# Optimization experiments

Hardware: AMD Instinct MI355X
Metric: run time of the kernel (lower is better)

Reference implementation:

```python
"""One inference step of a hybrid decoder layer stack (Hymba-style parallel head groups).

Each layer: RMSNorm -> single combined input projection whose columns are partitioned
between two parallel head groups reading the same normalised input:
  A) Griffin RG-LRU recurrent group (12 heads x 128): gelu gate branch * RG-LRU(conv4(x_a))
  B) short gated convolution group (8 channel groups x 128): B * conv3(C * v)
Each group output gets a per-head RMSNorm; the outputs are concatenated and sent through
ONE output projection, added to the residual. Then RMSNorm -> gated MLP whose gate branch
passes a causal depthwise width-3 convolution before GeLU (ConvFFN), residual add.
A final RMSNorm closes the trunk. 16 learned meta tokens are prepended to prompt sequences.

Inputs:
  x_prompt        (BATCH, SEQ, D_MODEL)
  x_sample        (DEC_BATCH, DEC_SEQ, D_MODEL)
  state_lru_h     (DEPTH, DEC_BATCH, D_A)              RG-LRU hidden state
  state_lru_conv  (DEPTH, DEC_BATCH, CONV_A-1, D_A)    last 3 pre-conv rows of RG-LRU branch
  state_sconv     (DEPTH, DEC_BATCH, CONV_B-1, D_B)    last 2 rows of C*v (short-conv input)
  state_ffn_conv  (DEPTH, DEC_BATCH, CONV_F-1, D_FF)   last 2 up-projected gate rows of ConvFFN
  meta_tokens     (N_META, D_MODEL)
  per-layer weights stacked on a leading DEPTH axis, g_final (D_MODEL,)

Output tuple:
  y_prompt            (BATCH, SEQ, D_MODEL)
  y_sample            (DEC_BATCH, DEC_SEQ, D_MODEL)
  new_p_lru_h         (DEPTH, BATCH, D_A)
  new_p_lru_conv      (DEPTH, BATCH, CONV_A-1, D_A)
  new_p_sconv         (DEPTH, BATCH, CONV_B-1, D_B)
  new_p_ffn_conv      (DEPTH, BATCH, CONV_F-1, D_FF)
  new_s_lru_h         (DEPTH, DEC_BATCH, D_A)
  new_s_lru_conv      (DEPTH, DEC_BATCH, CONV_A-1, D_A)
  new_s_sconv         (DEPTH, DEC_BATCH, CONV_B-1, D_B)
  new_s_ffn_conv      (DEPTH, DEC_BATCH, CONV_F-1, D_FF)
"""
import jax, jax.numpy as jnp
from jax import lax

D_MODEL = 2048
BATCH = 4
SEQ = 2048
DEPTH = 1
DEC_BATCH = 128
DEC_SEQ = 8

N_META = 16
D_A = 1536
LRU_BLOCK = 128
N_LRU_BLOCKS = D_A // LRU_BLOCK
CONV_A = 4
LRU_C = 8.0
D_B = 1024
N_SC_GROUPS = 8
CONV_B = 3
D_MIX = D_A + D_B
D_IN = 2 * D_A + 3 * D_B
D_FF = 3 * D_MODEL
CONV_F = 3
EPS = 1e-6


def rmsnorm(x, g):
    xf = x.astype(jnp.float32)
    ms = jnp.mean(xf * xf, axis=-1, keepdims=True)
    return (xf * lax.rsqrt(ms + EPS) * g.astype(jnp.float32)).astype(x.dtype)


def group_rmsnorm(y, g, n_groups):
    shp = y.shape
    yf = y.astype(jnp.float32).reshape(shp[:-1] + (n_groups, shp[-1] // n_groups))
    ms = jnp.mean(yf * yf, axis=-1, keepdims=True)
    yn = (yf * lax.rsqrt(ms + EPS)).reshape(shp)
    return (yn * g.astype(jnp.float32)).astype(y.dtype)


def causal_dwconv(x, buf, w):
    width = w.shape[0]
    t_len = x.shape[1]
    xp = jnp.concatenate([buf.astype(x.dtype), x], axis=1)
    w = w.astype(x.dtype)
    y = xp[:, 0:t_len] * w[0]
    for k in range(1, width):
        y = y + xp[:, k:k + t_len] * w[k]
    return y, xp[:, t_len:]


def rg_lru(x, h0, w_gate_a, b_gate_a, w_gate_x, b_gate_x, lam):
    bsz, t_len, _ = x.shape
    xf = x.astype(jnp.float32)
    xb = xf.reshape(bsz, t_len, N_LRU_BLOCKS, LRU_BLOCK)
    r = jax.nn.sigmoid(jnp.einsum("btnk,nkj->btnj", xb, w_gate_a.astype(jnp.float32)).reshape(bsz, t_len, D_A)
                       + b_gate_a.astype(jnp.float32))
    i = jax.nn.sigmoid(jnp.einsum("btnk,nkj->btnj", xb, w_gate_x.astype(jnp.float32)).reshape(bsz, t_len, D_A)
                       + b_gate_x.astype(jnp.float32))
    log_a = -LRU_C * r * jax.nn.softplus(-lam.astype(jnp.float32))
    a = jnp.exp(log_a)
    u = jnp.sqrt(-jnp.expm1(2.0 * log_a)) * (i * xf)

    def step(h, au):
        a_t, u_t = au
        h = a_t * h + u_t
        return h, h

    h_last, hs = lax.scan(step, h0.astype(jnp.float32),
                          (jnp.swapaxes(a, 0, 1), jnp.swapaxes(u, 0, 1)))
    return jnp.swapaxes(hs, 0, 1), h_last


def hybrid_layer(x, st_h, st_rconv, st_sconv, st_fconv,
                 g_mix, w_in, conv_a_w, conv_a_b, w_gate_a, b_gate_a, w_gate_x, b_gate_x,
                 lru_lambda, conv_b_w, g_out_a, g_out_b, w_o, g_ffn, w_up, conv_f_w,
                 conv_f_b, w_down):
    xn = rmsnorm(x, g_mix)
    z = jnp.einsum("btd,de->bte", xn, w_in)
    xa, ga, gb, gc, vb = jnp.split(z, [D_A, 2 * D_A, 2 * D_A + D_B, 2 * D_A + 2 * D_B], axis=-1)
    xa_c, new_rconv = causal_dwconv(xa, st_rconv, conv_a_w)
    xa_c = xa_c + conv_a_b
    hs, new_h = rg_lru(xa_c, st_h, w_gate_a, b_gate_a, w_gate_x, b_gate_x, lru_lambda)
    y_a = jax.nn.gelu(ga) * hs.astype(x.dtype)
    u = gc * vb
    uc, new_sconv = causal_dwconv(u, st_sconv, conv_b_w)
    y_b = gb * uc
    y_mix = jnp.concatenate([group_rmsnorm(y_a, g_out_a, N_LRU_BLOCKS),
                             group_rmsnorm(y_b, g_out_b, N_SC_GROUPS)], axis=-1)
    x = x + jnp.einsum("bte,ed->btd", y_mix, w_o)
    xn2 = rmsnorm(x, g_ffn)
    up = jnp.einsum("btd,df->btf", xn2, w_up)
    gate, val = jnp.split(up, [D_FF], axis=-1)
    gate_c, new_fconv = causal_dwconv(gate, st_fconv, conv_f_w)
    hid = jax.nn.gelu(gate_c + conv_f_b) * val
    x = x + jnp.einsum("btf,fd->btd", hid, w_down)
    return x, new_h, new_rconv, new_sconv, new_fconv


def setup_inputs(seed: int = 0) -> dict:
    key = jax.random.key(seed)
    ks = jax.random.split(key, 32)
    f32 = jnp.float32
    L = DEPTH

    def nrm(k, shape, scale):
        return jax.random.normal(k, shape, f32) * scale

    a0 = jax.random.uniform(ks[15], (L, D_A), f32, 0.9, 0.999)
    return {
        "x_prompt": nrm(ks[0], (BATCH, SEQ, D_MODEL), 1.0),
        "x_sample": nrm(ks[1], (DEC_BATCH, DEC_SEQ, D_MODEL), 1.0),
        "state_lru_h": nrm(ks[2], (L, DEC_BATCH, D_A), 0.5),
        "state_lru_conv": nrm(ks[3], (L, DEC_BATCH, CONV_A - 1, D_A), 1.0),
        "state_sconv": nrm(ks[4], (L, DEC_BATCH, CONV_B - 1, D_B), 1.0),
        "state_ffn_conv": nrm(ks[5], (L, DEC_BATCH, CONV_F - 1, D_FF), 1.0),
        "meta_tokens": nrm(ks[6], (N_META, D_MODEL), 1.0),
        "g_mix": 1.0 + nrm(ks[7], (L, D_MODEL), 0.02),
        "w_in": nrm(ks[8], (L, D_MODEL, D_IN), D_MODEL ** -0.5),
        "conv_a_w": nrm(ks[9], (L, CONV_A, D_A), CONV_A ** -0.5),
        "conv_a_b": nrm(ks[10], (L, D_A), 0.02),
        "w_gate_a": nrm(ks[11], (L, N_LRU_BLOCKS, LRU_BLOCK, LRU_BLOCK), LRU_BLOCK ** -0.5),
        "b_gate_a": nrm(ks[12], (L, D_A), 0.02),
        "w_gate_x": nrm(ks[13], (L, N_LRU_BLOCKS, LRU_BLOCK, LRU_BLOCK), LRU_BLOCK ** -0.5),
        "b_gate_x": nrm(ks[14], (L, D_A), 0.02),
        "lru_lambda": jnp.log(a0) - jnp.log1p(-a0),
        "conv_b_w": nrm(ks[16], (L, CONV_B, D_B), CONV_B ** -0.5),
        "g_out_a": 1.0 + nrm(ks[17], (L, D_A), 0.02),
        "g_out_b": 1.0 + nrm(ks[18], (L, D_B), 0.02),
        "w_o": nrm(ks[19], (L, D_MIX, D_MODEL), D_MIX ** -0.5),
        "g_ffn": 1.0 + nrm(ks[20], (L, D_MODEL), 0.02),
        "w_up": nrm(ks[21], (L, D_MODEL, 2 * D_FF), D_MODEL ** -0.5),
        "conv_f_w": nrm(ks[22], (L, CONV_F, D_FF), CONV_F ** -0.5),
        "conv_f_b": nrm(ks[23], (L, D_FF), 0.02),
        "w_down": nrm(ks[24], (L, D_FF, D_MODEL), D_FF ** -0.5),
        "g_final": 1.0 + nrm(ks[25], (D_MODEL,), 0.02),
    }


def reference(x_prompt, x_sample, state_lru_h, state_lru_conv, state_sconv, state_ffn_conv,
              meta_tokens, g_mix, w_in, conv_a_w, conv_a_b, w_gate_a, b_gate_a, w_gate_x,
              b_gate_x, lru_lambda, conv_b_w, g_out_a, g_out_b, w_o, g_ffn, w_up, conv_f_w,
              conv_f_b, w_down, g_final):
    dt = x_prompt.dtype
    meta = jnp.broadcast_to(meta_tokens.astype(dt)[None], (BATCH, N_META, D_MODEL))
    xp = jnp.concatenate([meta, x_prompt], axis=1)
    xs = x_sample
    zero_h = jnp.zeros((BATCH, D_A), jnp.float32)
    zero_rconv = jnp.zeros((BATCH, CONV_A - 1, D_A), dt)
    zero_sconv = jnp.zeros((BATCH, CONV_B - 1, D_B), dt)
    zero_fconv = jnp.zeros((BATCH, CONV_F - 1, D_FF), dt)

    p_h, p_rc, p_sc, p_fc = [], [], [], []
    s_h, s_rc, s_sc, s_fc = [], [], [], []
    for l in range(DEPTH):
        lw = (g_mix[l], w_in[l], conv_a_w[l], conv_a_b[l], w_gate_a[l], b_gate_a[l],
              w_gate_x[l], b_gate_x[l], lru_lambda[l], conv_b_w[l], g_out_a[l], g_out_b[l],
              w_o[l], g_ffn[l], w_up[l], conv_f_w[l], conv_f_b[l], w_down[l])
        xp, h1, rc1, sc1, fc1 = hybrid_layer(xp, zero_h, zero_rconv, zero_sconv, zero_fconv, *lw)
        xs, h2, rc2, sc2, fc2 = hybrid_layer(xs, state_lru_h[l], state_lru_conv[l],
                                             state_sconv[l], state_ffn_conv[l], *lw)
        p_h.append(h1); p_rc.append(rc1); p_sc.append(sc1); p_fc.append(fc1)
        s_h.append(h2); s_rc.append(rc2); s_sc.append(sc2); s_fc.append(fc2)

    y_prompt = rmsnorm(xp, g_final)[:, N_META:]
    y_sample = rmsnorm(xs, g_final)
    return (y_prompt, y_sample,
            jnp.stack(p_h), jnp.stack(p_rc), jnp.stack(p_sc), jnp.stack(p_fc),
            jnp.stack(s_h), jnp.stack(s_rc), jnp.stack(s_sc), jnp.stack(s_fc))
```

## Files before the change

### kernel.hip

```cpp
#include <hip/hip_runtime.h>
#include <cstdio>

#ifndef REP_MASK
#define REP_MASK 0x00
#endif
#ifndef MK_N_LAUNCHES
#define MK_N_LAUNCHES 1
#endif

#define LAS __attribute__((address_space(3)))
#define CAS __attribute__((address_space(4)))
typedef unsigned short bf16_t;
typedef short bf16x8 __attribute__((ext_vector_type(8)));
typedef float f32x4 __attribute__((ext_vector_type(4)));
typedef unsigned u32x4 __attribute__((ext_vector_type(4)));
typedef unsigned u32x2 __attribute__((ext_vector_type(2)));

constexpr int D = 2048, NMETA = 16, SEQ = 2048, TP = SEQ + NMETA, NB = 4, MPR = NB * TP;
constexpr int NS = 128, TS = 8, MSR = NS * TS, M = MPR + MSR;
constexpr int MP = 9472;
constexpr int DA = 1536, DB = 1024, DIN = 6144, DMIX = 2560, DFF = 6144, NH = 12;
constexpr float EPS = 1e-6f;
constexpr int NCH = 33;
constexpr size_t O_YP = 0, O_YS = O_YP + (size_t)NB * SEQ * D, O_PH = O_YS + (size_t)MSR * D, O_PRC = O_PH + NB * DA,
// ... 59 lines not shown
__device__ __forceinline__ float* y_row_ptr(float* out, int r) {
    if (r >= M) return nullptr;
    int is_s, seq, t; row_decode(r, is_s, seq, t);
    if (is_s) return out + O_YS + (size_t)(r - MPR) * D;
    return t < NMETA ? nullptr : out + O_YP + ((size_t)seq * SEQ + (t - NMETA)) * D;
}

namespace pg8 {
constexpr int BM = 256, BK = 64, HALF = 128, HTB = HALF * BK * 2, STAGE_BYTES = 8 * HTB, NXCD = 8, WGM = 2;
__host__ __device__ __forceinline__ int lds_byte(int r, int c) { const int st = (r >> 4) * 2 + (c >> 5), rr = r & 15, cc = c & 31, ob = rr * 64 + cc * 2; return st * 1024 + (ob ^ (((ob >> 9) & 1) << 5)); }
__host__ __device__ __forceinline__ void stage_rc(int b, int& R, int& C) { const int st = b / 1024, sb = b % 1024, swz = sb ^ (((sb >> 9) & 1) << 5); R = (st >> 1) * 16 + swz / 64; C = (st & 1) * 32 + (swz % 64) / 2; }
struct Unit { int pm, pn, kb, nk, piece, lu, idx; };
struct Gemm { const bf16_t* A; const bf16_t* Bt; int nM, nN, K; size_t a_tstep, a_hstep; };
struct StaticOrder {
    int nM, nN, nwg, G, c, nt, split, nfull, nleft, limit = 1 << 20, first = 0;
    __device__ __forceinline__ void init(int nM_, int nN_, int G_, int c_, int nt_, int split_) { nM = nM_; nN = nN_; nwg = nM * nN; G = G_; c = c_; nt = nt_; nfull = (nwg / G) * G; nleft = nwg - nfull;
        split = (split_ > 1 && nleft > 0 && nleft * split_ <= G && (nt / split_) * split_ == nt && ((nt / split_) & 1) == 0) ? split_ : 1; }
    __device__ __forceinline__ void map(int L, Unit& u) const {
        int wgid = L; { const int q = nwg / NXCD, r = nwg % NXCD, xcd = wgid % NXCD, off = wgid / NXCD; wgid = (xcd < r ? xcd * (q + 1) : r * (q + 1) + (xcd - r) * q) + off; }
        const int nig = WGM * nN, gid = wgid / nig, rem = wgid - gid * nig, fm = gid * WGM, glast = nM % WGM;
        if (nM - fm >= WGM || glast == 0) { u.pm = fm + (rem & (WGM - 1)); u.pn = rem / WGM; }
        else { u.pm = fm + rem % glast; u.pn = rem / glast; }
    }
    __device__ __forceinline__ bool next(int i, Unit& u) const {
        u.kb = 0; u.nk = nt; u.piece = -1; u.lu = 0; u.idx = i;
        i += first; if (i >= limit) return false;
        const long L = (long)i * G + c;
        if (L < nfull || split == 1) { if (L >= nwg) return false; map((int)L, u); return true; }
        if (L >= nfull + G || c >= nleft * split) return false;
        u.lu = c % nleft; u.piece = c / nleft; u.nk = nt / split; u.kb = u.piece * u.nk; map(nfull + u.lu, u); return true;
    }
};

template <int P, int A, int Mi>
__device__ __forceinline__ void reduce_rowgroup(f32x4 (&acc)[2][2][4][2], const float* slab0, int tid) {
    const float* sp = slab0 + (size_t)((A * 4 + Mi) * 4) * 8192 + tid * 4;
#pragma unroll
    for (int b = 0; b < 2; ++b)
#pragma unroll
        for (int n = 0; n < 2; ++n) {
            f32x4 sum = (f32x4){0.f, 0.f, 0.f, 0.f};
#pragma unroll
            for (int src = 0; src < 4; ++src) { if (src == P) sum += acc[A][b][Mi][n]; else sum += *(const f32x4*)(sp + (size_t)src * 8192 + (b * 2 + n) * 2048); }
            acc[A][b][Mi][n] = sum;
        }
}
template <class Epi, bool FFNMAP, bool ALIGN_EPI, bool SP2>
__device__ __forceinline__ void gemm_phase(LAS unsigned char* lds, const Gemm g, const StaticOrder& S, const Epi& E, float* slabs, unsigned* tickets, bool dry = false) {
    int tid = threadIdx.x; asm volatile("" : "+v"(tid));
    const int wid = __builtin_amdgcn_readfirstlane(tid >> 6), lane = tid & 63, wr = wid >> 2, wc = wid & 3, fr = lane & 15, fq = lane >> 4;
    const int K = g.K;
    unsigned voffA[2], voffB[2];
#pragma unroll
    for (int i = 0; i < 2; ++i) { int R, C; stage_rc(tid * 16 + i * 8192, R, C); const int Ra = FFNMAP ? (126 * (R >> 6) + (R & 63)) : R;
        voffA[i] = (unsigned)(Ra * K + C) * 2u; voffB[i] = (unsigned)(R * K + C) * 2u; }
    const size_t kstep = (size_t)(BK * 2);
    const size_t hstepA = g.a_hstep, tstepA = g.a_tstep;
    const size_t hstepB = (size_t)HALF * K * 2, tstepB = 2 * hstepB;
    const unsigned ldsw = (unsigned)wid * 1024u;
    const int aoff = lds_byte(wr * 64 + fr, fq * 8), boff = lds_byte(wc * 32 + fr, fq * 8);
#define PG8_SA(b, h) (((b) * 2 + (h)) * HTB)
#define PG8_SB(b, h) ((4 + (b) * 2 + (h)) * HTB)
#define PG8_STAGE(bufoff, gbase, voff) do { _Pragma("unroll") for (int _i = 0; _i < 2; ++_i) \
        __builtin_amdgcn_global_load_lds((const unsigned*)((const char*)(gbase) + (voff)[_i]), (LAS unsigned*)(lds + (bufoff) + ldsw + _i * 8192), 16, 0, 0); } while (0)
#define PG8_LDA(dst, b, h) do { _Pragma("unroll") for (int m = 0; m < 4; ++m) _Pragma("unroll") for (int k = 0; k < 2; ++k) dst[m][k] = *(const LAS bf16x8*)(lds + PG8_SA(b, h) + aoff + m * 2048 + k * 1024); } while (0)
#define PG8_LDB(dst, b, h) do { _Pragma("unroll") for (int n = 0; n < 2; ++n) _Pragma("unroll") for (int k = 0; k < 2; ++k) dst[n][k] = *(const LAS bf16x8*)(lds + PG8_SB(b, h) + boff + n * 2048 + k * 1024); } while (0)
#define PG8_MMA(ai, bj, At, Bt) do { __builtin_amdgcn_s_setprio(1); _Pragma("unroll") for (int m = 0; m < 4; ++m) _Pragma("unroll") for (int n = 0; n < 2; ++n) _Pragma("unroll") for (int k = 0; k < 2; ++k) \
        acc[ai][bj][m][n] = __builtin_amdgcn_mfma_f32_16x16x32_bf16(Bt[n][k], At[m][k], acc[ai][bj][m][n], 0, 0, 0); __builtin_amdgcn_s_setprio(0); } while (0)
#define PG8_WAIT_V(n) asm volatile("s_waitcnt vmcnt(" #n ")" ::: "memory")
#define PG8_WAIT_L(n) asm volatile("s_waitcnt lgkmcnt(" #n ")" ::: "memory")
#define PG8_BAR __builtin_amdgcn_s_barrier()
#define PG8_SCHED __builtin_amdgcn_sched_barrier(0)
    Unit cur, nxt; int ui = 0;
    if (!S.next(0, cur)) return;
    f32x4 acc[2][2][4][2];
#pragma unroll
    for (int a = 0; a < 2; ++a)
#pragma unroll
        for (int b = 0; b < 2; ++b)
#pragma unroll
            for (int m = 0; m < 4; ++m)
#pragma unroll
                for (int n = 0; n < 2; ++n) acc[a][b][m][n] = (f32x4){0.f, 0.f, 0.f, 0.f};
    bf16x8 At[4][2], B0[2][2], B1[2][2];
    const char* cA = (const char*)g.A + (size_t)cur.pm * tstepA + (size_t)cur.kb * kstep; const char* cB = (const char*)g.Bt + (size_t)cur.pn * tstepB + (size_t)cur.kb * kstep;
    if constexpr (SP2) {
        PG8_STAGE(PG8_SB(0, 0), cB, voffB); PG8_STAGE(PG8_SB(0, 1), cB + hstepB, voffB); PG8_STAGE(PG8_SA(0, 0), cA, voffA); PG8_STAGE(PG8_SA(0, 1), cA + hstepA, voffA);
        if (wr == 1) PG8_BAR;
        PG8_WAIT_V(2); PG8_BAR;
        PG8_STAGE(PG8_SB(1, 0), cB + kstep, voffB); PG8_STAGE(PG8_SA(1, 0), cA + kstep, voffA); PG8_STAGE(PG8_SB(1, 1), cB + hstepB + kstep, voffB);
        PG8_WAIT_V(6); PG8_BAR;
    } else {
        PG8_STAGE(PG8_SB(0, 0), cB, voffB); PG8_STAGE(PG8_SA(0, 0), cA, voffA); PG8_STAGE(PG8_SB(0, 1), cB + hstepB, voffB); PG8_STAGE(PG8_SA(0, 1), cA + hstepA, voffA);
        if (wr == 1) PG8_BAR;
        PG8_WAIT_V(4); PG8_BAR;
        PG8_STAGE(PG8_SB(1, 0), cB + kstep, voffB); PG8_STAGE(PG8_SA(1, 0), cA + kstep, voffA); PG8_STAGE(PG8_SB(1, 1), cB + hstepB + kstep, voffB);
        PG8_WAIT_V(6); PG8_BAR;
    }
    for (;;) {
        const bool has_next = S.next(ui + 1, nxt);
        const char* nA = has_next ? (const char*)g.A + (size_t)nxt.pm * tstepA + (size_t)nxt.kb * kstep : cA; const char* nB = has_next ? (const char*)g.Bt + (size_t)nxt.pn * tstepB + (size_t)nxt.kb * kstep : cB;
        const int nt = cur.nk;
        for (int t = 0; t < nt; t += 2) {
            const bool last = (t == nt - 2);
            const char* a1 = cA + (size_t)(t + 1) * kstep;
            const char* a2 = last ? nA : cA + (size_t)(t + 2) * kstep; const char* b2 = last ? nB : cB + (size_t)(t + 2) * kstep;
            const char* a3 = a2 + kstep; const char* b3 = b2 + kstep;
// ... 150 lines not shown
                float ss = 0.f;
#pragma unroll
                for (int bj = 0; bj < 2; ++bj) {
                    float xf[8]; unpack8(xv[m][bj], xf);
                    const f32x4 a0 = acc[ai][bj][m][0], a1 = acc[ai][bj][m][1];
                    const f32x4 v0 = (f32x4){a0[0] + xf[0], a0[1] + xf[1], a0[2] + xf[2], a0[3] + xf[3]}, v1 = (f32x4){a1[0] + xf[4], a1[1] + xf[5], a1[2] + xf[6], a1[3] + xf[7]};
                    ss += (v0[0] * v0[0] + v0[1] * v0[1]) + (v0[2] * v0[2] + v0[3] * v0[3]) + (v1[0] * v1[0] + v1[1] * v1[1]) + (v1[2] * v1[2] + v1[3] * v1[3]);
                    if (valid) { u32x4 w; w.x = cvt_pk_bf16(v0[0], v0[1]); w.y = cvt_pk_bf16(v0[2], v0[3]); w.z = cvt_pk_bf16(v1[0], v1[1]); w.w = cvt_pk_bf16(v1[2], v1[3]);
                        *(u32x4*)(xb + (size_t)r * D + col0 + bj * 128) = w; }
                }
                ss += __shfl_xor(ss, 16); ss += __shfl_xor(ss, 32);
                if (valid && fq == 0) ssq[(size_t)r * 32 + u.pn * 4 + wc] = ss;
            }
        }
    }
};
struct EpiOut {
    static constexpr bool SPLIT = true;
    const bf16_t* x1b; bf16_t* x2b;
    __device__ __forceinline__ void operator()(const Acc& acc, const pg8::Unit& u, int wr, int wc, int fr, int fq, unsigned gmask = 0xffu) const {
        asm volatile("" : "+v"(fr), "+v"(fq));
        const int col0 = u.pn * 256 + wc * 32 + 8 * fq;
#pragma unroll
        for (int ai = 0; ai < 2; ++ai) {
            if (!((gmask >> (ai * 4)) & 0xfu)) continue;
            u32x4 xv[4][2];
#pragma unroll
            for (int m = 0; m < 4; ++m) {
                const int r = u.pm * 256 + ai * 128 + wr * 64 + m * 16 + fr;
                const bf16_t* xr = x1b + (size_t)(r < M ? r : 0) * D + col0;
#pragma unroll
                for (int bj = 0; bj < 2; ++bj) xv[m][bj] = *(const u32x4*)(xr + bj * 128);
            }
#pragma unroll
            for (int m = 0; m < 4; ++m) {
                if (!((gmask >> (ai * 4 + m)) & 1u)) continue;
                const int r = u.pm * 256 + ai * 128 + wr * 64 + m * 16 + fr;
                if (r < M) {
#pragma unroll
                    for (int bj = 0; bj < 2; ++bj) {
                        float xf[8]; unpack8(xv[m][bj], xf);
                        const f32x4 a0 = acc[ai][bj][m][0], a1 = acc[ai][bj][m][1];
                        u32x4 w; w.x = cvt_pk_bf16(a0[0] + xf[0], a0[1] + xf[1]); w.y = cvt_pk_bf16(a0[2] + xf[2], a0[3] + xf[3]); w.z = cvt_pk_bf16(a1[0] + xf[4], a1[1] + xf[5]); w.w = cvt_pk_bf16(a1[2] + xf[6], a1[3] + xf[7]);
                        *(u32x4*)(x2b + (size_t)r * D + col0 + bj * 128) = w;
                    }
                }
            }
        }
    }
};
struct EpiFFN {
    static constexpr bool SPLIT = false;
    const float* st_fc; bf16_t* hid; float* out; const LAS float* rstab; const LAS float* wtab;
    __device__ __forceinline__ void operator()(Acc& acc, const pg8::Unit& u, int wr, int wc, int fr, int fq) const {
        asm volatile("" : "+v"(fr), "+v"(fq));
        const int gbase = 252 * u.pm - 2 + 126 * wr;
        const int f0 = 128 * u.pn + 32 * wc + 8 * fq;
        const LAS float* wt = wtab + u.idx * 512 + 32 * wc + 8 * fq;
        const f32x4 w0a = *(const LAS f32x4*)(wt), w0b = *(const LAS f32x4*)(wt + 4);
        const f32x4 w1a = *(const LAS f32x4*)(wt + 128), w1b = *(const LAS f32x4*)(wt + 128 + 4);
        const f32x4 w2a = *(const LAS f32x4*)(wt + 256), w2b = *(const LAS f32x4*)(wt + 256 + 4);
        const f32x4 bba = *(const LAS f32x4*)(wt + 384), bbb = *(const LAS f32x4*)(wt + 384 + 4);
        const LAS float* rt = rstab + u.idx * 256 + wr * 128 + fr;
#pragma unroll
        for (int ai = 0; ai < 2; ++ai)
#pragma unroll
            for (int m = 0; m < 4; ++m) {
                const float rs = rt[64 * ai + 16 * m];
#pragma unroll
                for (int bj = 0; bj < 2; ++bj)
#pragma unroll
                    for (int n = 0; n < 2; ++n) acc[ai][bj][m][n] *= rs;
            }
        const bool has_samples = 252 * u.pm + 252 > MPR;
#pragma unroll
        for (int ai = 0; ai < 2; ++ai)
#pragma unroll
            for (int m = 0; m < 4; ++m) {
                const int j = 64 * ai + 16 * m + fr, r = gbase + j;
                const bool valid = (j >= 2) && (r < M);
                const f32x4 c0 = acc[ai][0][m][0], c1 = acc[ai][0][m][1];
                const int pai = (m == 0) ? (ai == 0 ? 0 : ai - 1) : ai, pm_ = (m == 0) ? (ai == 0 ? 0 : 3) : m - 1;
                const f32x4 q0 = acc[pai][0][pm_][0], q1 = acc[pai][0][pm_][1];
                f32x4 p1a, p1b, p2a, p2b;
#pragma unroll
                for (int e = 0; e < 4; ++e) {
                    p1a[e] = dppf<0x111>(dppf<0x121>(0.f, q0[e]), c0[e]); p1b[e] = dppf<0x111>(dppf<0x121>(0.f, q1[e]), c1[e]);
                    p2a[e] = dppf<0x112>(dppf<0x122>(0.f, q0[e]), c0[e]); p2b[e] = dppf<0x112>(dppf<0x122>(0.f, q1[e]), c1[e]);
                }
                int is_s, seq, t; row_decode(valid ? r : 0, is_s, seq, t);
                if (!has_samples) {
                    const f32x4 zz = (f32x4){0.f, 0.f, 0.f, 0.f};
                    if (t == 0) { p1a = zz; p1b = zz; }
                    if (t < 2) { p2a = zz; p2b = zz; }
                } else if (valid && t < 2) {
                    f32x4 s0a = (f32x4){0.f, 0.f, 0.f, 0.f}, s0b = s0a, s1a = s0a, s1b = s0a;
                    if (is_s) { const float* sp = st_fc + (size_t)seq * 2 * DFF + f0; s0a = *(const f32x4*)sp; s0b = *(const f32x4*)(sp + 4); s1a = *(const f32x4*)(sp + DFF); s1b = *(const f32x4*)(sp + DFF + 4); }
                    if (t == 0) { p1a = s1a; p1b = s1b; p2a = s0a; p2b = s0b; } else { p2a = s1a; p2b = s1b; }
                }
                const f32x4 ga = w0a * p2a + w1a * p1a + w2a * c0 + bba, gb = w0b * p2b + w1b * p1b + w2b * c1 + bbb;
                const f32x4 va = acc[ai][1][m][0], vb = acc[ai][1][m][1];
                if (valid) {
                    u32x4 w;
                    w.x = cvt_pk_bf16(gelu_tanh(ga[0]) * va[0], gelu_tanh(ga[1]) * va[1]); w.y = cvt_pk_bf16(gelu_tanh(ga[2]) * va[2], gelu_tanh(ga[3]) * va[3]);
                    w.z = cvt_pk_bf16(gelu_tanh(gb[0]) * vb[0], gelu_tanh(gb[1]) * vb[1]); w.w = cvt_pk_bf16(gelu_tanh(gb[2]) * vb[2], gelu_tanh(gb[3]) * vb[3]);
                    *(u32x4*)(hid + (size_t)r * DFF + f0) = w;
                    const int T = is_s ? TS : TP;
                    if (t >= T - 2) { float* so = out + (is_s ? O_SFC : O_PFC) + ((size_t)seq * 2 + (t - (T - 2))) * DFF + f0; *(f32x4*)so = c0; *(f32x4*)(so + 4) = c1; }
                }
                if (m & 1) __builtin_amdgcn_sched_barrier(0);
            }
    }
};
__device__ __forceinline__ void ffn_rstd_table(const float* ssq, const float* cw, const float* cb, LAS float* tab, LAS float* wtab, const pg8::StaticOrder& S) {
    const int tid = opaque_tid(), q = tid >> 1, half = tid & 1;
    pg8::Unit u;
    for (int i = 0; S.next(i, u); ++i) {
        { const int k = tid >> 7, c = tid & 127, f = 128 * u.pn + c; wtab[i * 512 + tid] = k < 3 ? cw[k * DFF + f] : cb[f]; }
        int r = 252 * u.pm - 2 + 126 * (q >> 7) + (q & 127); r = r < 0 ? 0 : (r >= M ? M - 1 : r);
        const float* sp = ssq + (size_t)r * 32 + 16 * half;
        const f32x4 a = *(const f32x4*)sp, b = *(const f32x4*)(sp + 4), c = *(const f32x4*)(sp + 8), d = *(const f32x4*)(sp + 12);
        float sm = (((a[0] + a[1]) + (a[2] + a[3])) + ((b[0] + b[1]) + (b[2] + b[3]))) + (((c[0] + c[1]) + (c[2] + c[3])) + ((d[0] + d[1]) + (d[2] + d[3])));
        sm += __shfl_xor(sm, 1);
        if (half == 0) tab[i * 256 + q] = __builtin_amdgcn_rsqf(sm * (1.0f / D) + EPS);
    }
}

struct EpiProbe {
    static constexpr bool SPLIT = false;
    bf16_t* hid;
    __device__ __forceinline__ void operator()(const Acc& acc, const pg8::Unit& u, int wr, int wc, int fr, int fq) const {
        asm volatile("" : "+v"(fr), "+v"(fq));
        const int gbase = 252 * u.pm - 2 + 126 * wr, f0 = 128 * u.pn + 32 * wc + 8 * fq;
#pragma unroll
        for (int ai = 0; ai < 2; ++ai)
#pragma unroll
            for (int m = 0; m < 4; ++m) {
                const int j = 64 * ai + 16 * m + fr, r = gbase + j;
                if (j >= 2 && r < M) { const f32x4 a = acc[ai][0][m][0] + acc[ai][1][m][0], b = acc[ai][0][m][1] + acc[ai][1][m][1];
                    u32x4 w; w.x = cvt_pk_bf16(a[0], a[1]); w.y = cvt_pk_bf16(a[2], a[3]); w.z = cvt_pk_bf16(b[0], b[1]); w.w = cvt_pk_bf16(b[2], b[3]);
                    *(u32x4*)(hid + (size_t)r * DFF + f0) = w; }
            }
    }
};

__device__ __forceinline__ int invperm32(int q) { return 16 * ((q >> 2) & 1) + 4 * (q >> 3) + (q & 3); }
__device__ __forceinline__ void p0_transpose_item(const float* W, int K, int N, const float* kscale, bf16_t* WT, int mode, LAS float* scr, int item, int lane) {
    const int nblk = N / 32, kb = item / nblk, nb = item % nblk, k0 = 64 * kb, n0 = 32 * nb;
    float v[32];
    const float* src = W + (size_t)(k0 + (lane >> 5)) * N + n0 + (lane & 31);
#pragma unroll
    for (int i = 0; i < 32; ++i) v[i] = src[(size_t)(2 * i) * N];
#pragma unroll
    for (int i = 0; i < 32; ++i) scr[(2 * i + (lane >> 5)) * 33 + (lane & 31)] = v[i];
    asm volatile("s_waitcnt lgkmcnt(0)" ::: "memory");
    int rbase = n0;
    if (mode == 1) { const int bj = n0 >= DFF ? 1 : 0, f = n0 - bj * DFF; rbase = 256 * (f >> 7) + 128 * bj + (f & 96); }
    const int c = lane & 7;
    f32x4 ks0 = (f32x4){1.f, 1.f, 1.f, 1.f}, ks1 = ks0;
    if (kscale) { ks0 = *(const f32x4*)(kscale + k0 + 8 * c); ks1 = *(const f32x4*)(kscale + k0 + 8 * c + 4); }
#pragma unroll
    for (int j = 0; j < 4; ++j) { const int n = (lane >> 3) + 8 * j; const LAS float* sp = scr + (8 * c) * 33 + n;
        u32x4 o; o.x = cvt_pk_bf16(sp[0 * 33] * ks0[0], sp[1 * 33] * ks0[1]); o.y = cvt_pk_bf16(sp[2 * 33] * ks0[2], sp[3 * 33] * ks0[3]);
        o.z = cvt_pk_bf16(sp[4 * 33] * ks1[0], sp[5 * 33] * ks1[1]); o.w = cvt_pk_bf16(sp[6 * 33] * ks1[2], sp[7 * 33] * ks1[3]);
        *(u32x4*)(WT + (size_t)(rbase + (mode == 2 ? n : invperm32(n))) * K + k0 + 8 * c) = o; }
    asm volatile("s_waitcnt lgkmcnt(0)" ::: "memory");
}
constexpr int I_IN = (D / 64) * (DIN / 32), I_O = (DMIX / 64) * (D / 32), I_UP = (D / 64) * (2 * DFF / 32), I_DN = (DFF / 64) * (D / 32), I_G = 2 * NH * 8;
constexpr int IT_O = I_IN, IT_UP = IT_O + I_O, IT_DN = IT_UP + I_UP, IT_G = IT_DN + I_DN, IT_END = IT_G + I_G;
__device__ __forceinline__ void convert_items(PRef p, LAS unsigned char* lds, int rank, int nwaves, int lo, int hi) {
    const int tid_ = opaque_tid(), lane = tid_ & 63, wave = tid_ >> 6;
    unsigned char* ws = p.ws;
    LAS float* scr = (LAS float*)(lds + wave * 16384);
    for (int it = lo + rank; it < hi; it += nwaves) {
        int r = it;
        if (r < I_IN) { p0_transpose_item(p.w_in, D, DIN, p.g_mix, (bf16_t*)(ws + WS_WIN), 0, scr, r, lane); continue; } r -= I_IN;
        if (r < I_O) { p0_transpose_item(p.w_o, DMIX, D, nullptr, (bf16_t*)(ws + WS_WO), 0, scr, r, lane); continue; } r -= I_O;
        if (r < I_UP) { p0_transpose_item(p.w_up, D, 2 * DFF, p.g_ffn, (bf16_t*)(ws + WS_WUP), 1, scr, r, lane); continue; } r -= I_UP;
        if (r < I_DN) { p0_transpose_item(p.w_down, DFF, D, nullptr, (bf16_t*)(ws + WS_WDN), 0, scr, r, lane); continue; } r -= I_DN;
        { const int mat = r >> 3, sub = r & 7, gsel = mat / NH, n = mat % NH;
          p0_transpose_item((gsel ? p.w_gate_x : p.w_gate_a) + (size_t)n * 128 * 128, 128, 128, nullptr, (bf16_t*)(ws + WS_WG) + (size_t)mat * 128 * 128, 0, scr, sub, lane); }
    }
}
constexpr int P1_TAIL_WG0 = (888 % 256), P4_TAIL_WG0 = (296 % 256) * P4_SPLIT, MIX_IDLE_WG0 = 228, IT_S1 = IT_O + 10600, IT_S2 = IT_S1 + 1600, IT_S3 = IT_S2 + 1600;
__device__ __forceinline__ void phase0(PRef p, LAS unsigned char* lds, int G) {
    const int tid = opaque_tid(), lane = tid & 63, wave = tid >> 6;
    unsigned char* ws = p.ws;
    const int gw = blockIdx.x * 8 + wave, NGW = G * 8;
    convert_items(p, lds, gw, NGW, 0, IT_O);
    convert_items(p, lds, gw, NGW, IT_G, IT_END);
    { bf16_t* xb = (bf16_t*)(ws + WS_XB) + (size_t)16 * D; float* rstd1 = (float*)(ws + WS_RS1);
      for (int m = gw; m < M; m += NGW) {
          const f32x4* xr = (const f32x4*)x_row_ptr(p.x_prompt, p.x_sample, p.meta, m) + lane;
          f32x4 v[8]; float s = 0.f;
#pragma unroll
          for (int j = 0; j < 8; ++j) { v[j] = xr[64 * j]; s += (v[j][0] * v[j][0] + v[j][1] * v[j][1]) + (v[j][2] * v[j][2] + v[j][3] * v[j][3]); }
          s = wave_sum(s);
// ... 360 lines not shown
    }
    nloc = mine > 0u ? mine : 1u; nx = cnt > 0u ? cnt : 1u;
}
__device__ __forceinline__ void xcd_barrier(const XcdBarrier& b) {
    asm volatile("s_waitcnt vmcnt(0)" ::: "memory");
    __syncthreads();
    if (threadIdx.x == 0) {
        unsigned* bar = b.bar;
        __builtin_amdgcn_s_waitcnt(0);
        unsigned nloc = b.st[0], nx = b.st[1];
        if (nloc == 0u) { xcd_barrier_complete(bar, b.x, nloc, nx); b.st[0] = nloc; b.st[1] = nx; }
        const unsigned old = xb_add(&bar[XB_XSUB(b.x)], 1u);
        const unsigned gen = old / nloc;
        if (old + 1u == (gen + 1u) * nloc) {
            __builtin_amdgcn_fence(__ATOMIC_RELEASE, "agent");
            asm volatile("s_waitcnt vmcnt(0)" ::: "memory");
            const unsigned og = xb_add(&bar[XB_TOP], 1u);
            const unsigned tg = og / nx;
            if (og + 1u == (tg + 1u) * nx) xb_add(&bar[XB_TOPGEN], 1u);
            else XB_SPIN(xb_ld(&bar[XB_TOPGEN]) == tg, bar);
            __builtin_amdgcn_fence(__ATOMIC_ACQUIRE, "agent");
            xb_add(&bar[XB_XGEN(b.x)], 1u);
            asm volatile("s_waitcnt vmcnt(0)" ::: "memory");
        } else {
            XB_SPIN(xb_ld(&bar[XB_XGEN(b.x)]) == gen, bar);
            __builtin_amdgcn_fence(__ATOMIC_ACQUIRE, "agent");
            asm volatile("s_waitcnt vmcnt(0)" ::: "memory");
        }
    }
    __syncthreads();
}

constexpr int LDS_BYTES = 131072 + 1024 + 8 * 1024 + 8 * 2048;
constexpr int N_PHASES = 8;
__global__ void __launch_bounds__(512, 2) hymba_fwd(Params p) {
    extern __shared__ __attribute__((aligned(16))) unsigned char lds_raw[];
    LAS unsigned char* lds = (LAS unsigned char*)lds_raw;
    constexpr int G = GRID;
    if ((int)gridDim.x != GRID) return;
    const CAS Params* kp = (const CAS Params*)__builtin_amdgcn_kernarg_segment_ptr();
#define P_HERE (*({ const CAS Params* q_ = kp; asm volatile("" : "+s"(q_)); q_; }))
    unsigned char* ws = p.ws;
    volatile LAS unsigned* misc = (volatile LAS unsigned*)(lds + 131072);
    if (threadIdx.x < 8) misc[threadIdx.x] = 0u;
    __syncthreads();
    XcdBarrier bar = xcd_barrier_post((unsigned*)ws, misc);
    const int lo = p.ph_lo, hi = p.ph_hi;
#ifndef PH_MASK
#define PH_MASK 0xff
#endif
#define IN(k) (((PH_MASK >> (k)) & 1) && lo <= (k) && (k) < hi)
#define SEAM(k) do { if (IN(k) && IN((k) + 1)) xcd_barrier(bar); } while (0)
#define REPEAT(k) for (int rep_ = 0; rep_ < ((((REP_MASK) >> (k)) & 1) ? 2 : 1); ++rep_, (rep_ < ((((REP_MASK) >> (k)) & 1) ? 2 : 1) ? xcd_barrier(bar) : (void)0))
    if (IN(0)) REPEAT(0) phase0(P_HERE, lds, G);
    SEAM(0);
    if (IN(1)) REPEAT(1) {
        pg8::Gemm g{(const bf16_t*)(ws + WS_XB) + (size_t)16 * D, (const bf16_t*)(ws + WS_WIN), MP / 256, DIN / 256, D, (size_t)256 * D * 2, (size_t)128 * D * 2};
        pg8::StaticOrder S; S.init(g.nM, g.nN, G, (int)blockIdx.x, D / 64, 1);
        LAS float* rstab1 = (LAS float*)(lds + 131072 + 1024);
        rstd1_table((const float*)(ws + WS_RS1), rstab1, S); __syncthreads();
        PRef q = P_HERE; EpiZ E{rstab1, (bf16_t*)(ws + WS_Z), q.out};
        pg8::gemm_phase<EpiZ, false, true, true>(lds, g, S, E, nullptr, nullptr);
        if ((int)blockIdx.x >= P1_TAIL_WG0 && G == 256) convert_items(P_HERE, lds, ((int)blockIdx.x - P1_TAIL_WG0) * 8 + (opaque_tid() >> 6), (G - P1_TAIL_WG0) * 8, IT_O, IT_S1);
        else if (G != 256) convert_items(P_HERE, lds, (int)blockIdx.x * 8 + (opaque_tid() >> 6), G * 8, IT_O, IT_S3);
    }
    SEAM(1);
    if (IN(2)) REPEAT(2) mixer_phase<1>(P_HERE, lds, G);
    SEAM(2);
    if (IN(3)) REPEAT(3) mixer_phase<2>(P_HERE, lds, G);
    SEAM(3);
    if (IN(4)) REPEAT(4) {
        pg8::Gemm g{(const bf16_t*)(ws + WS_YM), (const bf16_t*)(ws + WS_WO), MP / 256, D / 256, DMIX, (size_t)256 * DMIX * 2, (size_t)128 * DMIX * 2};
        pg8::StaticOrder S; S.init(g.nM, g.nN, G, (int)blockIdx.x, DMIX / 64, P4_SPLIT);
        EpiX1 E{(bf16_t*)(ws + WS_XB) + (size_t)16 * D, (float*)(ws + WS_SSQ)};
        pg8::gemm_phase<EpiX1, false, true, true>(lds, g, S, E, (float*)(ws + WS_Z), (unsigned*)ws + CW_TK4 + rep_ * 128 * 64);
        if ((int)blockIdx.x >= P4_TAIL_WG0 && G == 256) convert_items(P_HERE, lds, ((int)blockIdx.x - P4_TAIL_WG0) * 8 + (opaque_tid() >> 6), (G - P4_TAIL_WG0) * 8, IT_S3, IT_G);
        else if (G != 256) convert_items(P_HERE, lds, (int)blockIdx.x * 8 + (opaque_tid() >> 6), G * 8, IT_S3, IT_G);
    }
    SEAM(4);
    if (IN(5)) REPEAT(5) {
        pg8::Gemm g{(const bf16_t*)(ws + WS_XB) + (size_t)14 * D, (const bf16_t*)(ws + WS_WUP), 37, 2 * DFF / 256, D, (size_t)252 * D * 2, (size_t)64 * D * 2};
        pg8::StaticOrder S; S.init(g.nM, g.nN, G, (int)blockIdx.x, D / 64, 1);
        LAS float* rstab = (LAS float*)(lds + 131072 + 1024); LAS float* wtab = rstab + 8 * 256;
        PRef q = P_HERE; ffn_rstd_table((const float*)(ws + WS_SSQ), q.conv_f_w, q.conv_f_b, rstab, wtab, S); __syncthreads();
        EpiFFN E{q.st_fc, (bf16_t*)(ws + WS_Z), q.out, rstab, wtab};
        if ((REP_MASK >> 10) & 1) { EpiProbe Ep{(bf16_t*)(ws + WS_Z)}; pg8::gemm_phase<EpiProbe, true, true, true>(lds, g, S, Ep, nullptr, nullptr); xcd_barrier(bar); }
        pg8::gemm_phase<EpiFFN, true, true, true>(lds, g, S, E, nullptr, nullptr);
    }
    SEAM(5);
    if (IN(6)) {
        pg8::Gemm g{(const bf16_t*)(ws + WS_Z), (const bf16_t*)(ws + WS_WDN), MP / 256, D / 256, DFF, (size_t)256 * DFF * 2, (size_t)128 * DFF * 2};
        pg8::StaticOrder S; S.init(g.nM, g.nN, G, (int)blockIdx.x, DFF / 64, P6_SPLIT);
        EpiOut E{(const bf16_t*)(ws + WS_XB) + (size_t)16 * D, (bf16_t*)(ws + WS_YM)};
        pg8::gemm_phase<EpiOut, false, true, true>(lds, g, S, E, (float*)(ws + WS_WIN), (unsigned*)ws + CW_TK6);
    }
    SEAM(6);
    if (IN(7)) REPEAT(7) final_phase(P_HERE, G);
#undef IN
#undef SEAM
}

extern "C" void kernel_launch(void* const* d_in, const int* in_sizes, int n_in, void* d_out, int out_size, void* d_ws, size_t ws_size, hipStream_t stream) {
    static int grid = 0;
    if (grid == 0) {
        if (n_in != 26 || (size_t)out_size != O_END || ws_size < WS_END) { fprintf(stderr, "kernel_launch: unexpected problem (n_in %d, out %d, ws %zu; need ws >= %zu)\n", n_in, out_size, ws_size, (size_t)WS_END); grid = -1; return; }
        int dev = 0, cus = 0, per_cu = 0;
        hipGetDevice(&dev); hipDeviceGetAttribute(&cus, hipDeviceAttributeMultiprocessorCount, dev);
        if (hipFuncSetAttribute((const void*)hymba_fwd, hipFuncAttributeMaxDynamicSharedMemorySize, LDS_BYTES) != hipSuccess) { fprintf(stderr, "kernel_launch: hipFuncSetAttribute failed\n"); grid = -1; return; }
        if (hipOccupancyMaxActiveBlocksPerMultiprocessor(&per_cu, (const void*)hymba_fwd, 512, LDS_BYTES) != hipSuccess || per_cu < 1) { fprintf(stderr, "kernel_launch: occupancy query says %d\n", per_cu); grid = -1; return; }
        if (cus < GRID) { fprintf(stderr, "kernel_launch: built for a %d-CU device, found %d CUs\n", GRID, cus); grid = -1; return; }
        grid = GRID;
    }
    if (grid < 0) return;
    Params p{};
    const float** f = (const float**)&p;
    for (int i = 0; i < 26; ++i) f[i] = (const float*)d_in[i];
    p.out = (float*)d_out; p.ws = (unsigned char*)d_ws;
    if (hipMemsetAsync(d_ws, 0, CTL_WORDS * 4, stream) != hipSuccess) { fprintf(stderr, "kernel_launch: memset failed\n"); return; }
    if (MK_N_LAUNCHES == 1) {
        p.ph_lo = 0; p.ph_hi = N_PHASES;
        hipLaunchKernelGGL(hymba_fwd, dim3(grid), dim3(512), LDS_BYTES, stream, p);
    } else {
        for (int k = 0; k < N_PHASES; ++k) { p.ph_lo = k; p.ph_hi = k + 1; hipLaunchKernelGGL(hymba_fwd, dim3(grid), dim3(512), LDS_BYTES, stream, p); }
    }
}
```

Measured before the change: 1.067 ms.

## Remap FFN A-rows so conv taps sit in-lane and add plain epilogue path

The FFN up-projection GEMM now loads A rows in a permuted order, so each lane's four consecutive MFMA rows are adjacent sequence positions. The ConvFFN causal width-3 taps can then mostly come from the same lane's registers, which cuts the cross-lane DPP shuffles to the block edges. A templated PLAIN epilogue variant skips row decoding, sequence-boundary state handling and state writes for tiles away from sequence starts and ends. The rstd scale is read as one vector per lane. The unused probe epilogue is removed and an optional barrier probe is added behind REP_MASK.

```diff
diff --git a/kernel.hip b/kernel.hip
--- a/kernel.hip
+++ b/kernel.hip
@@ -135,7 +135,7 @@
     const int K = g.K;
     unsigned voffA[2], voffB[2];
 #pragma unroll
-    for (int i = 0; i < 2; ++i) { int R, C; stage_rc(tid * 16 + i * 8192, R, C); const int Ra = FFNMAP ? (126 * (R >> 6) + (R & 63)) : R;
+    for (int i = 0; i < 2; ++i) { int R, C; stage_rc(tid * 16 + i * 8192, R, C); const int Ra = FFNMAP ? (126 * (R >> 6) + 4 * (R & 15) + ((R >> 4) & 3)) : R;
         voffA[i] = (unsigned)(Ra * K + C) * 2u; voffB[i] = (unsigned)(R * K + C) * 2u; }
     const size_t kstep = (size_t)(BK * 2);
     const size_t hstepA = g.a_hstep, tstepA = g.a_tstep;
@@ -392,64 +392,76 @@
 struct EpiFFN {
     static constexpr bool SPLIT = false;
     const float* st_fc; bf16_t* hid; float* out; const LAS float* rstab; const LAS float* wtab;
-    __device__ __forceinline__ void operator()(Acc& acc, const pg8::Unit& u, int wr, int wc, int fr, int fq) const {
-        asm volatile("" : "+v"(fr), "+v"(fq));
-        const int gbase = 252 * u.pm - 2 + 126 * wr;
-        const int f0 = 128 * u.pn + 32 * wc + 8 * fq;
-        const LAS float* wt = wtab + u.idx * 512 + 32 * wc + 8 * fq;
-        const f32x4 w0a = *(const LAS f32x4*)(wt), w0b = *(const LAS f32x4*)(wt + 4);
-        const f32x4 w1a = *(const LAS f32x4*)(wt + 128), w1b = *(const LAS f32x4*)(wt + 128 + 4);
-        const f32x4 w2a = *(const LAS f32x4*)(wt + 256), w2b = *(const LAS f32x4*)(wt + 256 + 4);
-        const f32x4 bba = *(const LAS f32x4*)(wt + 384), bbb = *(const LAS f32x4*)(wt + 384 + 4);
-        const LAS float* rt = rstab + u.idx * 256 + wr * 128 + fr;
-#pragma unroll
-        for (int ai = 0; ai < 2; ++ai)
+    template <bool PLAIN>
+    __device__ __forceinline__ void body(Acc& acc, const pg8::Unit& u, int wr, int wc, int fr, int fq, int gbase, int f0,
+                                         const f32x4 (&wv)[4][2]) const {
+#pragma unroll
+        for (int ai = 0; ai < 2; ++ai) {
+            f32x4 s3[2], s2[2];
+#pragma unroll
+            for (int n = 0; n < 2; ++n)
+#pragma unroll
+                for (int e = 0; e < 4; ++e) {
+                    const float o3 = ai == 0 ? 0.f : dppf<0x121>(0.f, acc[0][0][3][n][e]), o2 = ai == 0 ? 0.f : dppf<0x121>(0.f, acc[0][0][2][n][e]);
+                    s3[n][e] = dppf<0x111>(o3, acc[ai][0][3][n][e]); s2[n][e] = dppf<0x111>(o2, acc[ai][0][2][n][e]);
+                }
 #pragma unroll
             for (int m = 0; m < 4; ++m) {
-                const float rs = rt[64 * ai + 16 * m];
-#pragma unroll
-                for (int bj = 0; bj < 2; ++bj)
-#pragma unroll
-                    for (int n = 0; n < 2; ++n) acc[ai][bj][m][n] *= rs;
-            }
-        const bool has_samples = 252 * u.pm + 252 > MPR;
-#pragma unroll
-        for (int ai = 0; ai < 2; ++ai)
-#pragma unroll
-            for (int m = 0; m < 4; ++m) {
-                const int j = 64 * ai + 16 * m + fr, r = gbase + j;
-                const bool valid = (j >= 2) && (r < M);
+                const int j = 64 * ai + 4 * fr + m, r = gbase + j;
                 const f32x4 c0 = acc[ai][0][m][0], c1 = acc[ai][0][m][1];
-                const int pai = (m == 0) ? (ai == 0 ? 0 : ai - 1) : ai, pm_ = (m == 0) ? (ai == 0 ? 0 : 3) : m - 1;
-                const f32x4 q0 = acc[pai][0][pm_][0], q1 = acc[pai][0][pm_][1];
-                f32x4 p1a, p1b, p2a, p2b;
-#pragma unroll
-                for (int e = 0; e < 4; ++e) {
-                    p1a[e] = dppf<0x111>(dppf<0x121>(0.f, q0[e]), c0[e]); p1b[e] = dppf<0x111>(dppf<0x121>(0.f, q1[e]), c1[e]);
-                    p2a[e] = dppf<0x112>(dppf<0x122>(0.f, q0[e]), c0[e]); p2b[e] = dppf<0x112>(dppf<0x122>(0.f, q1[e]), c1[e]);
-                }
-                int is_s, seq, t; row_decode(valid ? r : 0, is_s, seq, t);
-                if (!has_samples) {
-                    const f32x4 zz = (f32x4){0.f, 0.f, 0.f, 0.f};
-                    if (t == 0) { p1a = zz; p1b = zz; }
-                    if (t < 2) { p2a = zz; p2b = zz; }
-                } else if (valid && t < 2) {
-                    f32x4 s0a = (f32x4){0.f, 0.f, 0.f, 0.f}, s0b = s0a, s1a = s0a, s1b = s0a;
-                    if (is_s) { const float* sp = st_fc + (size_t)seq * 2 * DFF + f0; s0a = *(const f32x4*)sp; s0b = *(const f32x4*)(sp + 4); s1a = *(const f32x4*)(sp + DFF); s1b = *(const f32x4*)(sp + DFF + 4); }
-                    if (t == 0) { p1a = s1a; p1b = s1b; p2a = s0a; p2b = s0b; } else { p2a = s1a; p2b = s1b; }
-                }
-                const f32x4 ga = w0a * p2a + w1a * p1a + w2a * c0 + bba, gb = w0b * p2b + w1b * p1b + w2b * c1 + bbb;
+                f32x4 p1a = m == 0 ? s3[0] : acc[ai][0][m == 0 ? 0 : m - 1][0], p1b = m == 0 ? s3[1] : acc[ai][0][m == 0 ? 0 : m - 1][1];
+                f32x4 p2a = m == 0 ? s2[0] : (m == 1 ? s3[0] : acc[ai][0][m < 2 ? 0 : m - 2][0]), p2b = m == 0 ? s2[1] : (m == 1 ? s3[1] : acc[ai][0][m < 2 ? 0 : m - 2][1]);
+                bool valid = j >= 2;
+                int is_s = 0, seq = 0, t = 2;
+                if constexpr (!PLAIN) {
+                    valid = valid && (r < M);
+                    row_decode(valid ? r : 0, is_s, seq, t);
+                    if (valid && t < 2) {
+                        f32x4 s0a = (f32x4){0.f, 0.f, 0.f, 0.f}, s0b = s0a, s1a = s0a, s1b = s0a;
+                        if (is_s) { const float* sp = st_fc + (size_t)seq * 2 * DFF + f0; s0a = *(const f32x4*)sp; s0b = *(const f32x4*)(sp + 4); s1a = *(const f32x4*)(sp + DFF); s1b = *(const f32x4*)(sp + DFF + 4); }
+                        if (t == 0) { p1a = s1a; p1b = s1b; p2a = s0a; p2b = s0b; } else { p2a = s1a; p2b = s1b; }
+                    }
+                }
+                const f32x4 ga = wv[0][0] * p2a + wv[1][0] * p1a + wv[2][0] * c0 + wv[3][0], gb = wv[0][1] * p2b + wv[1][1] * p1b + wv[2][1] * c1 + wv[3][1];
                 const f32x4 va = acc[ai][1][m][0], vb = acc[ai][1][m][1];
                 if (valid) {
                     u32x4 w;
                     w.x = cvt_pk_bf16(gelu_tanh(ga[0]) * va[0], gelu_tanh(ga[1]) * va[1]); w.y = cvt_pk_bf16(gelu_tanh(ga[2]) * va[2], gelu_tanh(ga[3]) * va[3]);
                     w.z = cvt_pk_bf16(gelu_tanh(gb[0]) * vb[0], gelu_tanh(gb[1]) * vb[1]); w.w = cvt_pk_bf16(gelu_tanh(gb[2]) * vb[2], gelu_tanh(gb[3]) * vb[3]);
                     *(u32x4*)(hid + (size_t)r * DFF + f0) = w;
-                    const int T = is_s ? TS : TP;
-                    if (t >= T - 2) { float* so = out + (is_s ? O_SFC : O_PFC) + ((size_t)seq * 2 + (t - (T - 2))) * DFF + f0; *(f32x4*)so = c0; *(f32x4*)(so + 4) = c1; }
-                }
-                if (m & 1) __builtin_amdgcn_sched_barrier(0);
-            }
+                    if constexpr (!PLAIN) {
+                        const int T = is_s ? TS : TP;
+                        if (t >= T - 2) { float* so = out + (is_s ? O_SFC : O_PFC) + ((size_t)seq * 2 + (t - (T - 2))) * DFF + f0; *(f32x4*)so = c0; *(f32x4*)(so + 4) = c1; }
+                    }
+                }
+            }
+            __builtin_amdgcn_sched_barrier(0);
+        }
+    }
+    __device__ __forceinline__ void operator()(Acc& acc, const pg8::Unit& u, int wr, int wc, int fr, int fq) const {
+        asm volatile("" : "+v"(fr), "+v"(fq));
+        const int gbase = 252 * u.pm - 2 + 126 * wr;
+        const int f0 = 128 * u.pn + 32 * wc + 8 * fq;
+        const LAS float* wt = wtab + u.idx * 512 + 32 * wc + 8 * fq;
+        f32x4 wv[4][2];
+#pragma unroll
+        for (int k = 0; k < 4; ++k) { wv[k][0] = *(const LAS f32x4*)(wt + 128 * k); wv[k][1] = *(const LAS f32x4*)(wt + 128 * k + 4); }
+        const LAS float* rt = rstab + u.idx * 256 + wr * 128 + 4 * fr;
+#pragma unroll
+        for (int ai = 0; ai < 2; ++ai) {
+            const f32x4 rs4 = *(const LAS f32x4*)(rt + 64 * ai);
+#pragma unroll
+            for (int m = 0; m < 4; ++m)
+#pragma unroll
+                for (int bj = 0; bj < 2; ++bj)
+#pragma unroll
+                    for (int n = 0; n < 2; ++n) acc[ai][bj][m][n] *= rs4[m];
+        }
+        const int lo = gbase, hi = gbase + 127;
+        bool plain = hi < MPR && lo >= 0;
+#pragma unroll
+        for (int b2 = 0; b2 < NB; ++b2) { const int s0 = b2 * TP; if (lo <= s0 + 1 && hi >= s0) plain = false; if (lo <= s0 + TP - 1 && hi >= s0 + TP - 2) plain = false; }
+        if (plain) body<true>(acc, u, wr, wc, fr, fq, gbase, f0, wv); else body<false>(acc, u, wr, wc, fr, fq, gbase, f0, wv);
     }
 };
 __device__ __forceinline__ void ffn_rstd_table(const float* ssq, const float* cw, const float* cb, LAS float* tab, LAS float* wtab, const pg8::StaticOrder& S) {
@@ -465,24 +477,6 @@
         if (half == 0) tab[i * 256 + q] = __builtin_amdgcn_rsqf(sm * (1.0f / D) + EPS);
     }
 }
-
-struct EpiProbe {
-    static constexpr bool SPLIT = false;
-    bf16_t* hid;
-    __device__ __forceinline__ void operator()(const Acc& acc, const pg8::Unit& u, int wr, int wc, int fr, int fq) const {
-        asm volatile("" : "+v"(fr), "+v"(fq));
-        const int gbase = 252 * u.pm - 2 + 126 * wr, f0 = 128 * u.pn + 32 * wc + 8 * fq;
-#pragma unroll
-        for (int ai = 0; ai < 2; ++ai)
-#pragma unroll
-            for (int m = 0; m < 4; ++m) {
-                const int j = 64 * ai + 16 * m + fr, r = gbase + j;
-                if (j >= 2 && r < M) { const f32x4 a = acc[ai][0][m][0] + acc[ai][1][m][0], b = acc[ai][0][m][1] + acc[ai][1][m][1];
-                    u32x4 w; w.x = cvt_pk_bf16(a[0], a[1]); w.y = cvt_pk_bf16(a[2], a[3]); w.z = cvt_pk_bf16(b[0], b[1]); w.w = cvt_pk_bf16(b[2], b[3]);
-                    *(u32x4*)(hid + (size_t)r * DFF + f0) = w; }
-            }
-    }
-};
 
 __device__ __forceinline__ int invperm32(int q) { return 16 * ((q >> 2) & 1) + 4 * (q >> 3) + (q & 3); }
 __device__ __forceinline__ void p0_transpose_item(const float* W, int K, int N, const float* kscale, bf16_t* WT, int mode, LAS float* scr, int item, int lane) {
@@ -949,6 +943,7 @@
 #define IN(k) (((PH_MASK >> (k)) & 1) && lo <= (k) && (k) < hi)
 #define SEAM(k) do { if (IN(k) && IN((k) + 1)) xcd_barrier(bar); } while (0)
 #define REPEAT(k) for (int rep_ = 0; rep_ < ((((REP_MASK) >> (k)) & 1) ? 2 : 1); ++rep_, (rep_ < ((((REP_MASK) >> (k)) & 1) ? 2 : 1) ? xcd_barrier(bar) : (void)0))
+    if ((REP_MASK >> 12) & 1) { xcd_barrier(bar); xcd_barrier(bar); xcd_barrier(bar); xcd_barrier(bar); }
     if (IN(0)) REPEAT(0) phase0(P_HERE, lds, G);
     SEAM(0);
     if (IN(1)) REPEAT(1) {
@@ -981,7 +976,6 @@
         LAS float* rstab = (LAS float*)(lds + 131072 + 1024); LAS float* wtab = rstab + 8 * 256;
         PRef q = P_HERE; ffn_rstd_table((const float*)(ws + WS_SSQ), q.conv_f_w, q.conv_f_b, rstab, wtab, S); __syncthreads();
         EpiFFN E{q.st_fc, (bf16_t*)(ws + WS_Z), q.out, rstab, wtab};
-        if ((REP_MASK >> 10) & 1) { EpiProbe Ep{(bf16_t*)(ws + WS_Z)}; pg8::gemm_phase<EpiProbe, true, true, true>(lds, g, S, Ep, nullptr, nullptr); xcd_barrier(bar); }
         pg8::gemm_phase<EpiFFN, true, true, true>(lds, g, S, E, nullptr, nullptr);
     }
     SEAM(5);
```

Result: no change. 1.047 ms (-1.9%).
